# Optimization experiments

Measured on AMD Instinct MI355X. Metric: run time of the kernel, lower is better.

## Reference

```python
import math
import jax, jax.numpy as jnp
from jax import lax
import numpy as np

D_MODEL = 2048
BATCH = 2
SEQ = 4096
DEPTH = 4
DEC_BATCH = 32
DEC_SEQ = 4
PAST_LEN = 16384

HEAD_DIM = 64
N_HEADS_A = D_MODEL // 128
N_KV_A = 4
GROUP_A = N_HEADS_A // N_KV_A
WIDTH_A = N_HEADS_A * HEAD_DIM
KV_WIDTH_A = N_KV_A * HEAD_DIM
WINDOW = 128
N_BUCKETS = 32
MAX_DISTANCE = 128
N_HEADS_B = 4
DK_B = 128
DV_B = 256
WIDTH_BK = N_HEADS_B * DK_B
WIDTH_BV = N_HEADS_B * DV_B
GATE_RANK = 16
GATE_TAU = 16.0
GLA_CHUNK = 16
D_FF = 5632
CONV_W = 3
EPS = 1e-6
SPLITS = (WIDTH_A, KV_WIDTH_A, KV_WIDTH_A, WIDTH_BK, WIDTH_BK, WIDTH_BV, WIDTH_BV, GATE_RANK, D_MODEL, D_MODEL)
IN_COLS = sum(SPLITS)


def rms_norm(x, g):
    xf = x.astype(jnp.float32)
    y = xf * lax.rsqrt(jnp.mean(xf * xf, axis=-1, keepdims=True) + EPS)
    return (y * g.astype(jnp.float32)).astype(x.dtype)


def t5_bucket(d):
    d = jnp.maximum(d, 0)
    max_exact = N_BUCKETS // 2
    df = jnp.maximum(d, 1).astype(jnp.float32)
    large = max_exact + (jnp.log(df / max_exact) / math.log(MAX_DISTANCE / max_exact)
                         * (N_BUCKETS - max_exact)).astype(jnp.int32)
    large = jnp.minimum(large, N_BUCKETS - 1)
    return jnp.where(d < max_exact, d, large)


def window_bias(rel_bias, d):
    bias = jnp.transpose(rel_bias[t5_bucket(d)], (2, 0, 1))
    mask = (d >= 0) & (d < WINDOW)
    return bias, mask


def swa_core(q, k, v, bias, mask, sinks):
    B, N, C = q.shape[:3]
    S = k.shape[2]
    qg = q.reshape(B, N, C, N_KV_A, GROUP_A, HEAD_DIM)
    s = jnp.einsum('bnqkgd,bnskd->bnkgqs', qg, k).astype(jnp.float32) * (HEAD_DIM ** -0.5)
    s = s + bias.reshape(N_KV_A, GROUP_A, C, S).astype(jnp.float32)
    s = jnp.where(mask[None, :, None, None], s, -jnp.inf)
    sink = jnp.broadcast_to(sinks.reshape(N_KV_A, GROUP_A, 1, 1).astype(jnp.float32), s.shape[:-1] + (1,))
    p = jax.nn.softmax(jnp.concatenate([s, sink], axis=-1), axis=-1)[..., :-1]
    o = jnp.einsum('bnkgqs,bnskd->bnqkgd', p.astype(v.dtype), v)
    return o.reshape(B, N, C, WIDTH_A)


def swa_prompt(q, k, v, rel_bias, sinks):
    B, L = q.shape[:2]
    N = L // WINDOW
    qb = q.reshape(B, N, WINDOW, N_HEADS_A, HEAD_DIM)
    kb = k.reshape(B, N, WINDOW, N_KV_A, HEAD_DIM)
    vb = v.reshape(B, N, WINDOW, N_KV_A, HEAD_DIM)
    kband = jnp.concatenate([jnp.concatenate([jnp.zeros_like(kb[:, :1]), kb[:, :-1]], 1), kb], 2)
    vband = jnp.concatenate([jnp.concatenate([jnp.zeros_like(vb[:, :1]), vb[:, :-1]], 1), vb], 2)
    i = jnp.arange(WINDOW)[:, None]
    j = jnp.arange(2 * WINDOW)[None, :]
    bias, m = window_bias(rel_bias, i + WINDOW - j)
    first = (jnp.arange(N) == 0)[:, None, None] & (j < WINDOW)[None]
    mask = m[None] & ~first
    o = swa_core(qb, kband, vband, bias, mask, sinks)
    return o.reshape(B, L, WIDTH_A)


def swa_sample(q, k, v, win_k, win_v, rel_bias, sinks):
    B, T = q.shape[:2]
    R = win_k.shape[1]
    k_all = jnp.concatenate([win_k.astype(k.dtype), k], 1)
    v_all = jnp.concatenate([win_v.astype(v.dtype), v], 1)
    d = jnp.arange(T)[:, None] + R - jnp.arange(R + T)[None, :]
    bias, m = window_bias(rel_bias, d)
    o = swa_core(q[:, None], k_all[:, None], v_all[:, None], bias, m[None], sinks)[:, 0]
    return o, k_all[:, -R:], v_all[:, -R:]


def gla_chunked(q, k, v, g, s0):
    B, L, H = q.shape[:3]
    C = GLA_CHUNK if L % GLA_CHUNK == 0 else L
    N = L // C

    def to_chunks(t):
        return t.reshape(B, N, C, H, t.shape[-1]).transpose(1, 0, 3, 2, 4).astype(jnp.float32)

    qc, kc, vc, gc = to_chunks(q), to_chunks(k), to_chunks(v), to_chunks(g)
    b = jnp.cumsum(gc, axis=3)
    tri = jnp.arange(C)[:, None] >= jnp.arange(C)[None, :]
    decay = jnp.exp(jnp.where(tri[:, :, None], b[..., :, None, :] - b[..., None, :, :], -jnp.inf))
    a_intra = jnp.einsum('nbhid,nbhjd,nbhijd->nbhij', qc, kc, decay)
    o_intra = jnp.einsum('nbhij,nbhje->nbhie', a_intra, vc)
    b_last = b[..., -1:, :]
    q_inter = qc * jnp.exp(b)
    k_state = kc * jnp.exp(b_last - b)
    decay_last = jnp.exp(b_last[..., 0, :])

    def step(S, xs):
        qi, ks, vv, dl = xs
        o = jnp.einsum('bhid,bhde->bhie', qi, S)
        S = dl[..., None] * S + jnp.einsum('bhjd,bhje->bhde', ks, vv)
        return S, o

    s_fin, o_inter = lax.scan(step, s0.astype(jnp.float32), (q_inter, k_state, vc, decay_last))
    o = (o_intra + o_inter).transpose(1, 0, 3, 2, 4).reshape(B, L, H, v.shape[-1])
    return o.astype(v.dtype), s_fin


def block(x, win_k, win_v, s0, conv0, rel_bias,
          ln1, w_in, ln_q, ln_k, sinks, w_gk2, b_gk, ln_o, w_oa, w_ob, w_out,
          ln2, w_up, w_conv, b_conv, w_down):
    B, L, _ = x.shape
    h = rms_norm(x, ln1)
    proj = h @ w_in
    offs = np.cumsum(SPLITS)[:-1].tolist()
    qa, ka, va, qb, kb, vb, rb, gk_lr, ga, gb = jnp.split(proj, offs, axis=-1)
    qa = rms_norm(qa.reshape(B, L, N_HEADS_A, HEAD_DIM), ln_q)
    ka = rms_norm(ka.reshape(B, L, N_KV_A, HEAD_DIM), ln_k)
    va = va.reshape(B, L, N_KV_A, HEAD_DIM)
    if win_k is None:
        oa = swa_prompt(qa, ka, va, rel_bias, sinks)
        new_k, new_v = ka[:, -WINDOW:], va[:, -WINDOW:]
    else:
        oa, new_k, new_v = swa_sample(qa, ka, va, win_k, win_v, rel_bias, sinks)
    g = jax.nn.log_sigmoid((gk_lr @ w_gk2 + b_gk).astype(jnp.float32)) / GATE_TAU
    ob, s_new = gla_chunked(qb.reshape(B, L, N_HEADS_B, DK_B) * (DK_B ** -0.5),
                            kb.reshape(B, L, N_HEADS_B, DK_B),
                            vb.reshape(B, L, N_HEADS_B, DV_B),
                            g.reshape(B, L, N_HEADS_B, DK_B), s0)
    ob = rms_norm(ob, ln_o).reshape(B, L, WIDTH_BV) * jax.nn.silu(rb)
    mix = jax.nn.sigmoid(ga) * (oa @ w_oa) + jax.nn.sigmoid(gb) * (ob @ w_ob)
    x = x + mix @ w_out
    u = rms_norm(x, ln2) @ w_up
    up = jnp.concatenate([conv0.astype(u.dtype), u], 1)
    uc = sum(w_conv[i] * up[:, i:i + L] for i in range(CONV_W)) + b_conv
    val, gate = jnp.split(uc, 2, axis=-1)
    x = x + (jax.nn.gelu(gate) * val) @ w_down
    new_conv = up[:, -(CONV_W - 1):]
    return x, new_k, new_v, s_new.astype(x.dtype), new_conv


def setup_inputs(seed: int = 0) -> dict:
    key = jax.random.key(seed)
    ks = jax.random.split(key, 32)
    f = jnp.float32
    nrm = lambda k, shape, scale: jax.random.normal(k, shape, f) * scale
    gain = lambda k, shape: 1.0 + 0.01 * jax.random.normal(k, shape, f)
    return {
        "x_prompt": nrm(ks[0], (BATCH, SEQ, D_MODEL), 1.0),
        "x_sample": nrm(ks[1], (DEC_BATCH, DEC_SEQ, D_MODEL), 1.0),
        "cache_win_k": nrm(ks[2], (DEPTH, DEC_BATCH, min(WINDOW, PAST_LEN), N_KV_A, HEAD_DIM), 1.0),
        "cache_win_v": nrm(ks[3], (DEPTH, DEC_BATCH, min(WINDOW, PAST_LEN), N_KV_A, HEAD_DIM), 1.0),
        "state_gla": nrm(ks[4], (DEPTH, DEC_BATCH, N_HEADS_B, DK_B, DV_B), 2.0),
        "state_conv": nrm(ks[5], (DEPTH, DEC_BATCH, CONV_W - 1, 2 * D_FF), 1.0),
        "rel_bias": nrm(ks[6], (N_BUCKETS, N_HEADS_A), 0.5),
        "ln1": gain(ks[7], (DEPTH, D_MODEL)),
        "w_in": nrm(ks[8], (DEPTH, D_MODEL, IN_COLS), D_MODEL ** -0.5),
        "ln_q": gain(ks[9], (DEPTH, HEAD_DIM)),
        "ln_k": gain(ks[10], (DEPTH, HEAD_DIM)),
        "sinks": nrm(ks[11], (DEPTH, N_HEADS_A), 0.5),
        "w_gk2": nrm(ks[12], (DEPTH, GATE_RANK, WIDTH_BK), GATE_RANK ** -0.5),
        "b_gk": nrm(ks[13], (DEPTH, WIDTH_BK), 0.01),
        "ln_o": gain(ks[14], (DEPTH, DV_B)),
        "w_oa": nrm(ks[15], (DEPTH, WIDTH_A, D_MODEL), WIDTH_A ** -0.5),
        "w_ob": nrm(ks[16], (DEPTH, WIDTH_BV, D_MODEL), WIDTH_BV ** -0.5),
        "w_out": nrm(ks[17], (DEPTH, D_MODEL, D_MODEL), D_MODEL ** -0.5),
        "ln2": gain(ks[18], (DEPTH, D_MODEL)),
        "w_up": nrm(ks[19], (DEPTH, D_MODEL, 2 * D_FF), D_MODEL ** -0.5),
        "w_conv": nrm(ks[20], (DEPTH, CONV_W, 2 * D_FF), CONV_W ** -0.5),
        "b_conv": nrm(ks[21], (DEPTH, 2 * D_FF), 0.01),
        "w_down": nrm(ks[22], (DEPTH, D_FF, D_MODEL), D_FF ** -0.5),
    }


def reference(x_prompt, x_sample, cache_win_k, cache_win_v, state_gla, state_conv, rel_bias,
              ln1, w_in, ln_q, ln_k, sinks, w_gk2, b_gk, ln_o, w_oa, w_ob, w_out,
              ln2, w_up, w_conv, b_conv, w_down):
    xp, xs = x_prompt, x_sample
    Bp = x_prompt.shape[0]
    kp, vp, gp, cp = [], [], [], []
    ksm, vsm, gsm, csm = [], [], [], []
    for l in range(DEPTH):
        lw = (ln1[l], w_in[l], ln_q[l], ln_k[l], sinks[l], w_gk2[l], b_gk[l], ln_o[l],
              w_oa[l], w_ob[l], w_out[l], ln2[l], w_up[l], w_conv[l], b_conv[l], w_down[l])
        s0_p = jnp.zeros((Bp, N_HEADS_B, DK_B, DV_B), jnp.float32)
        c0_p = jnp.zeros((Bp, CONV_W - 1, 2 * D_FF), xp.dtype)
        xp, nk, nv, ng, nc = block(xp, None, None, s0_p, c0_p, rel_bias, *lw)
        kp.append(nk); vp.append(nv); gp.append(ng); cp.append(nc)
        xs, nk, nv, ng, nc = block(xs, cache_win_k[l], cache_win_v[l], state_gla[l], state_conv[l], rel_bias, *lw)
        ksm.append(nk); vsm.append(nv); gsm.append(ng); csm.append(nc)
    return (xp, xs,
            jnp.stack(kp), jnp.stack(vp), jnp.stack(gp), jnp.stack(cp),
            jnp.stack(ksm), jnp.stack(vsm), jnp.stack(gsm), jnp.stack(csm))
```

## Files before the change

kernel.hip:

```cpp
#include <hip/hip_runtime.h>
#include <cstdio>
#include <cstdint>
__device__ __forceinline__ int ltid() { int t = threadIdx.x; asm volatile("" : "+v"(t)); return t; }
__device__ __forceinline__ int lbid() { int t = blockIdx.x; asm volatile("" : "+s"(t)); return t; }
template <int CTRL> __device__ __forceinline__ float dppf(float v) { return __builtin_bit_cast(float, __builtin_amdgcn_update_dpp(0, __builtin_bit_cast(int, v), CTRL, 0xf, 0xf, true)); }
__device__ __forceinline__ float red8_sum(float v) { v += dppf<0xB1>(v); v += dppf<0x4E>(v); v += dppf<0x141>(v); return v; }
__device__ __forceinline__ float red16_sum(float v) { v = red8_sum(v); v += dppf<0x140>(v); return v; }
__device__ __forceinline__ float red16_max(float v) { v = fmaxf(v, dppf<0xB1>(v)); v = fmaxf(v, dppf<0x4E>(v)); v = fmaxf(v, dppf<0x141>(v)); v = fmaxf(v, dppf<0x140>(v)); return v; }
__device__ __forceinline__ float xrows_sum(float v) {
    const unsigned a = __builtin_bit_cast(unsigned, v);
    const auto r = __builtin_amdgcn_permlane16_swap(a, a, false, false);
    unsigned r0 = r[0], r1 = r[1]; asm volatile("" : "+v"(r0), "+v"(r1));
    v = __builtin_bit_cast(float, r0) + __builtin_bit_cast(float, r1);
    const unsigned c = __builtin_bit_cast(unsigned, v);
    const auto q = __builtin_amdgcn_permlane32_swap(c, c, false, false);
    unsigned q0 = q[0], q1 = q[1]; asm volatile("" : "+v"(q0), "+v"(q1));
    return __builtin_bit_cast(float, q0) + __builtin_bit_cast(float, q1);
}
__device__ __forceinline__ float xrows_max(float v) {
    const unsigned a = __builtin_bit_cast(unsigned, v);
    const auto r = __builtin_amdgcn_permlane16_swap(a, a, false, false);
    unsigned r0 = r[0], r1 = r[1]; asm volatile("" : "+v"(r0), "+v"(r1));
    v = fmaxf(__builtin_bit_cast(float, r0), __builtin_bit_cast(float, r1));
    const unsigned c = __builtin_bit_cast(unsigned, v);
// ... 833 lines not shown
#pragma unroll 1
        for (int tt = 0; tt < nts; ++tt) {
            const float ve = VV[tt * 256 + e];
            float o = 0.f;
#pragma unroll
            for (int q4 = 0; q4 < 16; ++q4) {
                const f32x4 a4 = *(const LAS f32x4*)(AL + tt * 128 + dh * 64 + 4 * q4), k4 = *(const LAS f32x4*)(KK + tt * 128 + dh * 64 + 4 * q4);
                S[4 * q4 + 0] = a4.x * S[4 * q4 + 0] + k4.x * ve; S[4 * q4 + 1] = a4.y * S[4 * q4 + 1] + k4.y * ve;
                S[4 * q4 + 2] = a4.z * S[4 * q4 + 2] + k4.z * ve; S[4 * q4 + 3] = a4.w * S[4 * q4 + 3] + k4.w * ve;
                if (OUTC) { const f32x4 c4 = *(const LAS f32x4*)(QQ + tt * 128 + dh * 64 + 4 * q4);
                    o += c4.x * S[4 * q4 + 0] + c4.y * S[4 * q4 + 1] + c4.z * S[4 * q4 + 2] + c4.w * S[4 * q4 + 3]; }
            }
            if (OUTC) OBF[(dh * 16 + tt) * 256 + e] = o;
        }
        __syncthreads();
        if (OUTC) {
#pragma unroll 1
            for (int s2 = 0; s2 < 2; ++s2) {
                const int tt = 2 * wave + s2;
                if (tt < nts) {
                    const size_t row = rowbase + t0 + tt;
                    const f32x4 oa = *(const LAS f32x4*)(OBF + tt * 256 + 4 * lane), ob = *(const LAS f32x4*)(OBF + (16 + tt) * 256 + 4 * lane);
                    const f32x4 o4 = oa + ob;
                    const float ss = wave_sum((o4.x * o4.x + o4.y * o4.y) + (o4.z * o4.z + o4.w * o4.w));
                    const float r = rsqrtf(ss * (1.0f / 256.0f) + EPS);
                    const f32x4 gn = *(const f32x4*)(ln_o + l * 256 + 4 * lane);
                    const v2u rw = *(const v2u*)(PROJ + row * NIN + C_RB + h * 256 + 4 * lane);
                    const float r0 = bfl(rw.x), r1 = bfh(rw.x), r2 = bfl(rw.y), r3 = bfh(rw.y);
                    v2u w; w.x = pk2(o4.x * r * gn.x * r0 * sigm(r0), o4.y * r * gn.y * r1 * sigm(r1)); w.y = pk2(o4.z * r * gn.z * r2 * sigm(r2), o4.w * r * gn.w * r3 * sigm(r3));
                    *(v2u*)(OB + row * 2048 + h * 256 + 4 * lane) = w;
                }
            }
            __syncthreads();
        }
    }
    if (Sout) {
#pragma unroll
        for (int i = 0; i < 64; ++i) Sout[(size_t)(dh * 64 + i) * 256 + e] = S[i];
    }
    if (!OUTC) {
        GS[tg * 128 + d] = gacc;
        __syncthreads();
        if (tid < 128) DLout[tid] = __expf(GS[tid] + GS[128 + tid] + GS[256 + tid] + GS[384 + tid]);
        __syncthreads();
    }
}
constexpr int GA_GK = 0, GA_TOT = 8192, GA_DL = 10240, GA_KT = 12288, GA_VT = 47104;
constexpr int GC_QL = 0, GC_KL = 34816, GC_VT = 69632;
__device__ __forceinline__ void gla_stage_vt(LAS unsigned char* vt, const bf16* vsrc  , int lane) {
#pragma unroll
    for (int it = 0; it < 8; ++it) {
        const int tok = it * 16 + (lane >> 2), ch = lane & 3;
        const v4u w = *(const v4u*)(vsrc + (size_t)tok * NIN + ch * 8);
        const unsigned ww[4] = {w.x, w.y, w.z, w.w};
#pragma unroll
        for (int e = 0; e < 4; ++e) { *(LAS bf16*)(vt + ((ch * 8 + 2 * e) * 136 + tok) * 2) = (bf16)(ww[e] & 0xffffu); *(LAS bf16*)(vt + ((ch * 8 + 2 * e + 1) * 136 + tok) * 2) = (bf16)(ww[e] >> 16); }
    }
}
__device__ __forceinline__ void gla_a_unit(LAS unsigned char* lds, int l, int h, size_t rowbase, const bf16* PROJ, const float* GK, const float* w_gk2, const float* b_gk, bf16* QT, bf16* KT, float* UT, float* DLout) {
    const int tid = ltid(), lane = tid & 63, wave = tid >> 6, d = tid & 127, seg = tid >> 7, lr = lane & 15, g = lane >> 4;
    LAS float* GKL = (LAS float*)(lds + GA_GK); LAS float* TOT = (LAS float*)(lds + GA_TOT); LAS float* DLL = (LAS float*)(lds + GA_DL);
    LAS unsigned char* KTL = lds + GA_KT; LAS unsigned char* VTW = lds + GA_VT + wave * 8704;
    *(LAS f32x4*)(GKL + tid * 4) = *(const f32x4*)(GK + rowbase * 16 + tid * 4);
    gla_stage_vt(VTW, PROJ + rowbase * NIN + C_VB + h * 256 + 32 * wave, lane);
    bf16 kraw[32], qraw[32];
#pragma unroll
    for (int ti = 0; ti < 32; ++ti) { const bf16* pp = PROJ + (rowbase + seg * 32 + ti) * NIN + h * 128 + d; kraw[ti] = pp[C_KB]; qraw[ti] = pp[C_QB]; }
    float wg[16];
#pragma unroll
    for (int r = 0; r < 16; ++r) wg[r] = w_gk2[((size_t)l * 16 + r) * 512 + h * 128 + d];
    const float bg = b_gk[l * 512 + h * 128 + d];
    __syncthreads();
    float gv[32]; float run = 0.f;
#pragma unroll
    for (int i = 0; i < 32; ++i) {
        const LAS f32x4* gp = (const LAS f32x4*)(GKL + (seg * 32 + i) * 16);
        const f32x4 k0 = gp[0], k1 = gp[1], k2 = gp[2], k3 = gp[3];
        float x = bg;
        x += k0.x * wg[0] + k0.y * wg[1] + k0.z * wg[2] + k0.w * wg[3]; x += k1.x * wg[4] + k1.y * wg[5] + k1.z * wg[6] + k1.w * wg[7];
        x += k2.x * wg[8] + k2.y * wg[9] + k2.z * wg[10] + k2.w * wg[11]; x += k3.x * wg[12] + k3.y * wg[13] + k3.z * wg[14] + k3.w * wg[15];
        run += logsig(x) * (1.0f / 16.0f); gv[i] = run;
    }
    TOT[seg * 128 + d] = run;
    __syncthreads();
    const float t0 = TOT[d], t1 = TOT[128 + d], t2 = TOT[256 + d], t3 = TOT[384 + d];
    const float off = seg == 0 ? 0.f : (seg == 1 ? t0 : (seg == 2 ? t0 + t1 : t0 + t1 + t2));
    if (seg == 0) { const float pd = __expf(((t0 + t1) + t2) + t3); DLL[d] = pd; DLout[d] = pd; }
    const size_t prow = rowbase + seg * 32;
#pragma unroll
    for (int i8 = 0; i8 < 4; ++i8) {
        float kt[8];
#pragma unroll
        for (int i = 0; i < 8; ++i) {
            const int ti = i8 * 8 + i; const float bb = off + gv[ti];
            const float kq = bf1(kraw[ti]), qq = bf1(qraw[ti]);
            kt[i] = kq * __expf(-bb);
            const float qt = qq * 0.08838834764831845f * __expf(bb);
            KT[(prow + ti) * 512 + h * 128 + d] = f2bf(kt[i]); QT[(prow + ti) * 512 + h * 128 + d] = f2bf(qt);
        }
        v4u w; w.x = pk2(kt[0], kt[1]); w.y = pk2(kt[2], kt[3]); w.z = pk2(kt[4], kt[5]); w.w = pk2(kt[6], kt[7]);
        *(LAS v4u*)(KTL + d * 272 + (seg * 32 + i8 * 8) * 2) = w;
    }
    __syncthreads();
    f32x4 acc[2][8];
#pragma unroll
    for (int mt = 0; mt < 2; ++mt)
#pragma unroll
        for (int nt = 0; nt < 8; ++nt) acc[mt][nt] = (f32x4){0.f, 0.f, 0.f, 0.f};
#pragma unroll
    for (int ks = 0; ks < 4; ++ks) {
        const v4u a0 = *(const LAS v4u*)(VTW + lr * 272 + (32 * ks + 8 * g) * 2), a1 = *(const LAS v4u*)(VTW + (16 + lr) * 272 + (32 * ks + 8 * g) * 2);
#pragma unroll
        for (int nt = 0; nt < 8; ++nt) {
            const v4u bf = *(const LAS v4u*)(KTL + (16 * nt + lr) * 272 + (32 * ks + 8 * g) * 2);
            acc[0][nt] = __builtin_amdgcn_mfma_f32_16x16x32_bf16(as_frag(bf), as_frag(a0), acc[0][nt], 0, 0, 0);
            acc[1][nt] = __builtin_amdgcn_mfma_f32_16x16x32_bf16(as_frag(bf), as_frag(a1), acc[1][nt], 0, 0, 0);
        }
    }
#pragma unroll
    for (int nt = 0; nt < 8; ++nt) { const f32x4 dl = *(const LAS f32x4*)(DLL + 16 * nt + 4 * g);
#pragma unroll
        for (int mt = 0; mt < 2; ++mt) *(f32x4*)(UT + (size_t)(32 * wave + 16 * mt + lr) * 128 + 16 * nt + 4 * g) = acc[mt][nt] * dl; }
    __syncthreads();
}
__device__ __forceinline__ void gla_scan2(int l, const float* GU, const float* GDL, bf16* GS, float* outG) {
    for (int blk = lbid(); blk < 8 * 256 * 64 / 512; blk += gridDim.x) {
        const int bh = blk >> 5; const unsigned rem = (unsigned)((blk & 31) * 512 + ltid()), e = rem >> 6, d2 = (rem & 63u) * 2u;
        const unsigned vo = e * 128u + d2;
        const float* gu = GU + (size_t)bh * NCH * 32768; const float* gd = GDL + (size_t)bh * NCH * 128; bf16* gs = GS + (size_t)bh * NCH * 32768;
        float s0 = 0.f, s1 = 0.f;
        float2 uu[NCH], dl[NCH];
#pragma unroll
        for (int i = 0; i < NCH; ++i) { uu[i] = *(const float2*)(gu + (size_t)i * 32768 + vo); dl[i] = *(const float2*)(gd + i * 128 + d2); }
#pragma unroll
        for (int i = 0; i < NCH; ++i) { *(unsigned*)(gs + (size_t)i * 32768 + vo) = pk2(s0, s1); s0 = dl[i].x * s0 + uu[i].x; s1 = dl[i].y * s1 + uu[i].y; }
        float* op = outG + ((size_t)(l * 8 + bh)) * 32768 + (size_t)d2 * 256 + e;
        op[0] = s0; op[256] = s1;
    }
}
__device__ __forceinline__ void gla_c_unit(LAS unsigned char* lds, int l, int h, size_t rowbase, const bf16* PROJ, const bf16* QT, const bf16* KT, const bf16* ST, const float* ln_o, bf16* OB) {
    const int tid = ltid(), lane = tid & 63, wave = tid >> 6, lr = lane & 15, g = lane >> 4;
    LAS unsigned char* QL = lds + GC_QL; LAS unsigned char* KL = lds + GC_KL; LAS unsigned char* VTW = lds + GC_VT + wave * 8704;
#pragma unroll
    for (int it = 0; it < 4; ++it) { const int idx = it * 512 + tid, row = idx >> 4, ch = idx & 15;
        *(LAS v4u*)(QL + row * 272 + ch * 16) = *(const v4u*)(QT + (rowbase + row) * 512 + h * 128 + ch * 8);
        *(LAS v4u*)(KL + row * 272 + ch * 16) = *(const v4u*)(KT + (rowbase + row) * 512 + h * 128 + ch * 8); }
    gla_stage_vt(VTW, PROJ + rowbase * NIN + C_VB + h * 256 + 32 * wave, lane);
    v4u sA[2][4];
#pragma unroll
    for (int mt = 0; mt < 2; ++mt)
#pragma unroll
        for (int ks = 0; ks < 4; ++ks) sA[mt][ks] = *(const v4u*)(ST + (size_t)(32 * wave + 16 * mt + lr) * 128 + 32 * ks + 8 * g);
    __syncthreads();
    f32x4 acc[2][8];
#pragma unroll
    for (int mi = 0; mi < 8; ++mi) {
        v4u qB[4];
#pragma unroll
        for (int ks = 0; ks < 4; ++ks) qB[ks] = *(const LAS v4u*)(QL + (16 * mi + lr) * 272 + (32 * ks + 8 * g) * 2);
        v2u pk[8];
#pragma unroll
        for (int nj = 0; nj < 8; ++nj) {
            if (nj <= mi) {
                f32x4 pt = {0.f, 0.f, 0.f, 0.f};
#pragma unroll
                for (int ks = 0; ks < 4; ++ks) { const v4u kA = *(const LAS v4u*)(KL + (16 * nj + lr) * 272 + (32 * ks + 8 * g) * 2);
                    pt = __builtin_amdgcn_mfma_f32_16x16x32_bf16(as_frag(kA), as_frag(qB[ks]), pt, 0, 0, 0); }
                if (nj == mi) {
#pragma unroll
                    for (int r = 0; r < 4; ++r) pt[r] = (4 * g + r <= lr) ? pt[r] : 0.f;
                }
                pk[nj].x = pk2(pt[0], pt[1]); pk[nj].y = pk2(pt[2], pt[3]);
            } else { pk[nj].x = 0u; pk[nj].y = 0u; }
        }
        f32x4 a0 = {0.f, 0.f, 0.f, 0.f}, a1 = {0.f, 0.f, 0.f, 0.f};
#pragma unroll
        for (int kj = 0; kj < 4; ++kj) {
            if (2 * kj <= mi) {
                v4u bfr; bfr.x = pk[2 * kj].x; bfr.y = pk[2 * kj].y; bfr.z = pk[2 * kj + 1].x; bfr.w = pk[2 * kj + 1].y;
                const v2u lo0 = *(const LAS v2u*)(VTW + lr * 272 + (32 * kj + 4 * g) * 2), hi0 = *(const LAS v2u*)(VTW + lr * 272 + (32 * kj + 16 + 4 * g) * 2);
                const v2u lo1 = *(const LAS v2u*)(VTW + (16 + lr) * 272 + (32 * kj + 4 * g) * 2), hi1 = *(const LAS v2u*)(VTW + (16 + lr) * 272 + (32 * kj + 16 + 4 * g) * 2);
                v4u f0; f0.x = lo0.x; f0.y = lo0.y; f0.z = hi0.x; f0.w = hi0.y;
                v4u f1; f1.x = lo1.x; f1.y = lo1.y; f1.z = hi1.x; f1.w = hi1.y;
                a0 = __builtin_amdgcn_mfma_f32_16x16x32_bf16(as_frag(f0), as_frag(bfr), a0, 0, 0, 0);
                a1 = __builtin_amdgcn_mfma_f32_16x16x32_bf16(as_frag(f1), as_frag(bfr), a1, 0, 0, 0);
            }
        }
#pragma unroll
        for (int ks = 0; ks < 4; ++ks) {
            a0 = __builtin_amdgcn_mfma_f32_16x16x32_bf16(as_frag(sA[0][ks]), as_frag(qB[ks]), a0, 0, 0, 0);
            a1 = __builtin_amdgcn_mfma_f32_16x16x32_bf16(as_frag(sA[1][ks]), as_frag(qB[ks]), a1, 0, 0, 0);
        }
        acc[0][mi] = a0; acc[1][mi] = a1;
        __builtin_amdgcn_sched_barrier(0);
    }
    v2u rbv[16];
#pragma unroll
    for (int t = 0; t < 16; ++t) rbv[t] = *(const v2u*)(PROJ + (rowbase + wave * 16 + t) * NIN + C_RB + h * 256 + 4 * lane);
    __syncthreads();
    LAS float* OL = (LAS float*)lds;
#pragma unroll
    for (int mi = 0; mi < 8; ++mi)
#pragma unroll
        for (int mt = 0; mt < 2; ++mt) *(LAS f32x4*)(OL + (16 * mi + lr) * 260 + 32 * wave + 16 * mt + 4 * g) = acc[mt][mi];
    __syncthreads();
    const f32x4 gn = *(const f32x4*)(ln_o + l * 256 + 4 * lane);
#pragma unroll
    for (int t = 0; t < 16; ++t) {
        const int tok = wave * 16 + t; const size_t row = rowbase + tok;
        const f32x4 o4 = *(const LAS f32x4*)(OL + tok * 260 + 4 * lane);
        const float ss = wave_sum((o4.x * o4.x + o4.y * o4.y) + (o4.z * o4.z + o4.w * o4.w));
        const float r = rsqrtf(ss * (1.0f / 256.0f) + EPS);
        const v2u rw = rbv[t];
        const float r0 = bfl(rw.x), r1 = bfh(rw.x), r2 = bfl(rw.y), r3 = bfh(rw.y);
        v2u w; w.x = pk2(o4.x * r * gn.x * r0 * sigm(r0), o4.y * r * gn.y * r1 * sigm(r1)); w.y = pk2(o4.z * r * gn.z * r2 * sigm(r2), o4.w * r * gn.w * r3 * sigm(r3));
        *(v2u*)(OB + row * 2048 + h * 256 + 4 * lane) = w;
    }
    __syncthreads();
}
__device__ __forceinline__ void gla_scan(int l, float* GU, const float* GDL, float* outG) {
    for (int idx = lbid() * 512 + ltid(); idx < 8 * 32768; idx += gridDim.x * 512) {
        const int bh = idx >> 15, de = idx & 32767, d = de >> 8;
        float S = 0.f;
#pragma unroll 1
        for (int c0 = 0; c0 < NCH; c0 += 8) {
            float uu[8], dl[8];
#pragma unroll
            for (int i = 0; i < 8; ++i) { uu[i] = GU[((size_t)(bh * NCH + c0 + i)) * 32768 + de]; dl[i] = GDL[(bh * NCH + c0 + i) * 128 + d]; }
#pragma unroll
            for (int i = 0; i < 8; ++i) { GU[((size_t)(bh * NCH + c0 + i)) * 32768 + de] = S; S = dl[i] * S + uu[i]; }
        }
        outG[((size_t)(l * 8 + bh)) * 32768 + de] = S;
    }
}
__device__ __forceinline__ float gelu_tanh(float x) { const float z = 1.5957691216057308f * (x + 0.044715f * x * x * x); return x * __builtin_amdgcn_rcpf(1.0f + __expf(-z)); }
__device__ __forceinline__ void phase_conv(int l, const bf16* U, const float* state_conv, const float* w_conv, const float* b_conv, bf16* ACT, float* outCP, float* outCS, int seg0, int nseg) {
    constexpr int NCG = DFF / 8;
    const int per = (nseg * NCG + (int)gridDim.x - 1) / (int)gridDim.x;
    for (int k = ltid() - 256; k >= 0 && k < per; k += 256) {
        const int idx = lbid() * per + k; if (idx >= nseg * NCG) break;
        const int seg = seg0 + idx / NCG, cg = idx % NCG, j0 = cg * 8;
        float wv[3][8], wgt[3][8], bv[8], bgt[8];
#pragma unroll
        for (int i = 0; i < 3; ++i) { const float* wp = w_conv + ((size_t)l * 3 + i) * NUP + j0;
            const f32x4 a = *(const f32x4*)wp, b4 = *(const f32x4*)(wp + 4), c = *(const f32x4*)(wp + DFF), d4 = *(const f32x4*)(wp + DFF + 4);
            wv[i][0] = a.x; wv[i][1] = a.y; wv[i][2] = a.z; wv[i][3] = a.w; wv[i][4] = b4.x; wv[i][5] = b4.y; wv[i][6] = b4.z; wv[i][7] = b4.w;
            wgt[i][0] = c.x; wgt[i][1] = c.y; wgt[i][2] = c.z; wgt[i][3] = c.w; wgt[i][4] = d4.x; wgt[i][5] = d4.y; wgt[i][6] = d4.z; wgt[i][7] = d4.w; }
        { const float* bp = b_conv + (size_t)l * NUP + j0; const f32x4 a = *(const f32x4*)bp, b4 = *(const f32x4*)(bp + 4), c = *(const f32x4*)(bp + DFF), d4 = *(const f32x4*)(bp + DFF + 4);
            bv[0] = a.x; bv[1] = a.y; bv[2] = a.z; bv[3] = a.w; bv[4] = b4.x; bv[5] = b4.y; bv[6] = b4.z; bv[7] = b4.w;
            bgt[0] = c.x; bgt[1] = c.y; bgt[2] = c.z; bgt[3] = c.w; bgt[4] = d4.x; bgt[5] = d4.y; bgt[6] = d4.z; bgt[7] = d4.w; }
        float p2v[8], p1v[8], p2g[8], p1g[8];
        size_t rowb; int ntok; float* outp = nullptr; int out_t0 = 0;
        if (seg < 256) {
            const int b = seg >> 7, t0 = (seg & 127) * 32; rowb = (size_t)b * SEQ + t0; ntok = 32;
            if (t0 == 0) {
#pragma unroll
                for (int e = 0; e < 8; ++e) { p2v[e] = 0.f; p1v[e] = 0.f; p2g[e] = 0.f; p1g[e] = 0.f; }
            } else {
                const v4u a = *(const v4u*)(U + (rowb - 2) * NUP + j0), b4 = *(const v4u*)(U + (rowb - 2) * NUP + DFF + j0), c = *(const v4u*)(U + (rowb - 1) * NUP + j0), d4 = *(const v4u*)(U + (rowb - 1) * NUP + DFF + j0);
                p2v[0] = bfl(a.x); p2v[1] = bfh(a.x); p2v[2] = bfl(a.y); p2v[3] = bfh(a.y); p2v[4] = bfl(a.z); p2v[5] = bfh(a.z); p2v[6] = bfl(a.w); p2v[7] = bfh(a.w);
                p2g[0] = bfl(b4.x); p2g[1] = bfh(b4.x); p2g[2] = bfl(b4.y); p2g[3] = bfh(b4.y); p2g[4] = bfl(b4.z); p2g[5] = bfh(b4.z); p2g[6] = bfl(b4.w); p2g[7] = bfh(b4.w);
                p1v[0] = bfl(c.x); p1v[1] = bfh(c.x); p1v[2] = bfl(c.y); p1v[3] = bfh(c.y); p1v[4] = bfl(c.z); p1v[5] = bfh(c.z); p1v[6] = bfl(c.w); p1v[7] = bfh(c.w);
                p1g[0] = bfl(d4.x); p1g[1] = bfh(d4.x); p1g[2] = bfl(d4.y); p1g[3] = bfh(d4.y); p1g[4] = bfl(d4.z); p1g[5] = bfh(d4.z); p1g[6] = bfl(d4.w); p1g[7] = bfh(d4.w);
            }
            if (t0 == SEQ - 32) { outp = outCP + ((size_t)(l * 2 + b) * 2) * NUP + j0; out_t0 = 30; }
        } else {
            const int b = seg - 256; rowb = (size_t)MP + b * 4; ntok = 4;
            const float* sp = state_conv + ((size_t)(l * 32 + b) * 2) * NUP + j0;
#pragma unroll
            for (int e = 0; e < 8; ++e) { p2v[e] = sp[e]; p2g[e] = sp[DFF + e]; p1v[e] = sp[NUP + e]; p1g[e] = sp[NUP + DFF + e]; }
            outp = outCS + ((size_t)(l * 32 + b) * 2) * NUP + j0; out_t0 = 2;
        }
#pragma unroll 1
        for (int t0 = 0; t0 < ntok; t0 += 4) {
            v4u la[4], lb[4];
#pragma unroll
            for (int i = 0; i < 4; ++i) { la[i] = *(const v4u*)(U + (rowb + t0 + i) * NUP + j0); lb[i] = *(const v4u*)(U + (rowb + t0 + i) * NUP + DFF + j0); }
#pragma unroll
            for (int i = 0; i < 4; ++i) {
                const int t = t0 + i; const v4u a = la[i], b4 = lb[i];
                const float cv[8] = {bfl(a.x), bfh(a.x), bfl(a.y), bfh(a.y), bfl(a.z), bfh(a.z), bfl(a.w), bfh(a.w)};
                const float cg2[8] = {bfl(b4.x), bfh(b4.x), bfl(b4.y), bfh(b4.y), bfl(b4.z), bfh(b4.z), bfl(b4.w), bfh(b4.w)};
                float act[8];
#pragma unroll
                for (int e = 0; e < 8; ++e) {
                    const float vc = wv[0][e] * p2v[e] + wv[1][e] * p1v[e] + wv[2][e] * cv[e] + bv[e];
                    const float gc = wgt[0][e] * p2g[e] + wgt[1][e] * p1g[e] + wgt[2][e] * cg2[e] + bgt[e];
                    act[e] = gelu_tanh(gc) * vc;
                    p2v[e] = p1v[e]; p1v[e] = cv[e]; p2g[e] = p1g[e]; p1g[e] = cg2[e];
                }
                v4u w; w.x = pk2(act[0], act[1]); w.y = pk2(act[2], act[3]); w.z = pk2(act[4], act[5]); w.w = pk2(act[6], act[7]);
                *(v4u*)(ACT + (rowb + t) * DFF + j0) = w;
                if (outp && t >= out_t0) { float* op = outp + (size_t)(t - out_t0) * NUP;
                    *(f32x4*)op = (f32x4){cv[0], cv[1], cv[2], cv[3]}; *(f32x4*)(op + 4) = (f32x4){cv[4], cv[5], cv[6], cv[7]};
                    *(f32x4*)(op + DFF) = (f32x4){cg2[0], cg2[1], cg2[2], cg2[3]}; *(f32x4*)(op + DFF + 4) = (f32x4){cg2[4], cg2[5], cg2[6], cg2[7]}; }
            }
        }
    }
}
__device__ __forceinline__ void phase_convfix(int l, const float* RAWB, const float* w_conv, const float* b_conv, bf16* ACT, float* outCP) {
    for (int grp = lbid() + (int)gridDim.x * (ltid() >> 4); grp < 32 * 44 && ltid() < 96; grp += (int)gridDim.x * 6) {
        const int idx = grp * 16 + (ltid() & 15);
        const int cg = idx & 15, pn = (idx >> 4) % 44, pm = idx / (16 * 44), c0 = 8 * cg, j0 = 128 * pn + c0;
        const float* rb = RAWB + ((size_t)(pm * 44 + pn) * 4) * 256;
        float r0v[8], r1v[8], r0g[8], r1g[8], p2v[8], p1v[8], p2g[8], p1g[8];
#pragma unroll
        for (int e = 0; e < 8; ++e) { r0v[e] = rb[c0 + e]; r0g[e] = rb[128 + c0 + e]; r1v[e] = rb[256 + c0 + e]; r1g[e] = rb[256 + 128 + c0 + e]; }
        if ((pm & 15) == 0) {
#pragma unroll
            for (int e = 0; e < 8; ++e) { p2v[e] = 0.f; p1v[e] = 0.f; p2g[e] = 0.f; p1g[e] = 0.f; }
        } else { const float* pb = RAWB + ((size_t)((pm - 1) * 44 + pn) * 4 + 2) * 256;
#pragma unroll
            for (int e = 0; e < 8; ++e) { p2v[e] = pb[c0 + e]; p2g[e] = pb[128 + c0 + e]; p1v[e] = pb[256 + c0 + e]; p1g[e] = pb[256 + 128 + c0 + e]; }
        }
        float a0[8], a1[8];
#pragma unroll
        for (int e = 0; e < 8; ++e) {
            const float w0v = w_conv[((size_t)l * 3 + 0) * NUP + j0 + e], w1v = w_conv[((size_t)l * 3 + 1) * NUP + j0 + e], w2v = w_conv[((size_t)l * 3 + 2) * NUP + j0 + e], bv = b_conv[(size_t)l * NUP + j0 + e];
            const float w0g = w_conv[((size_t)l * 3 + 0) * NUP + DFF + j0 + e], w1g = w_conv[((size_t)l * 3 + 1) * NUP + DFF + j0 + e], w2g = w_conv[((size_t)l * 3 + 2) * NUP + DFF + j0 + e], bg = b_conv[(size_t)l * NUP + DFF + j0 + e];
            a0[e] = gelu_tanh(w0g * p2g[e] + w1g * p1g[e] + w2g * r0g[e] + bg) * (w0v * p2v[e] + w1v * p1v[e] + w2v * r0v[e] + bv);
            a1[e] = gelu_tanh(w0g * p1g[e] + w1g * r0g[e] + w2g * r1g[e] + bg) * (w0v * p1v[e] + w1v * r0v[e] + w2v * r1v[e] + bv);
        }
        v4u w; w.x = pk2(a0[0], a0[1]); w.y = pk2(a0[2], a0[3]); w.z = pk2(a0[4], a0[5]); w.w = pk2(a0[6], a0[7]);
        *(v4u*)(ACT + (size_t)(256 * pm) * DFF + j0) = w;
        w.x = pk2(a1[0], a1[1]); w.y = pk2(a1[2], a1[3]); w.z = pk2(a1[4], a1[5]); w.w = pk2(a1[6], a1[7]);
        *(v4u*)(ACT + (size_t)(256 * pm + 1) * DFF + j0) = w;
        if ((pm & 15) == 15) { const int b = pm >> 4; float* op = outCP + ((size_t)(l * 2 + b) * 2) * NUP + j0;
#pragma unroll
            for (int e = 0; e < 8; ++e) { op[e] = rb[2 * 256 + c0 + e]; op[DFF + e] = rb[2 * 256 + 128 + c0 + e]; op[NUP + e] = rb[3 * 256 + c0 + e]; op[NUP + DFF + e] = rb[3 * 256 + 128 + c0 + e]; } }
    }
}
constexpr int SK_PITCH = 528, SK_BUF = 64 * SK_PITCH;
#define SK_LOAD(s_) do { _Pragma("unroll") for (int j = 0; j < 4; ++j) st[j] = *(const v4u*)(A + (size_t)(rb + 8 * j + (gl >> 5)) * lda + kh * KH + (s_) * 256 + 8 * (gl & 31)); \
                         _Pragma("unroll") for (int j = 0; j < 4; ++j) st[4 + j] = *(const v4u*)(Wt + (size_t)(cb + 8 * j + (gl >> 5)) * ldb + kh * KH + (s_) * 256 + 8 * (gl & 31)); } while (0)
#define SK_STORE(b_) do { _Pragma("unroll") for (int j = 0; j < 8; ++j) *(LAS v4u*)(lds + ((b_) * 2 + kh) * SK_BUF + (8 * j + (gl >> 5)) * SK_PITCH + (gl & 31) * 16) = st[j]; } while (0)
__device__ __forceinline__ f32x4 skinny_acc(LAS unsigned char* lds, const bf16* A, int lda, const bf16* Wt, int ldb, int K, int rb, int cb, f32x4 acc) {
    const int tid = ltid(), lane = tid & 63, wave = tid >> 6, lr = lane & 15, g = lane >> 4, mt = wave & 1, nt = (wave >> 1) & 1, kh = wave >> 2, gl = tid & 255;
    const int KH = K >> 1, ns = KH >> 8;
    v4u st[8];
    SK_LOAD(0); SK_STORE(0);
    __syncthreads();
#pragma unroll 1
    for (int s2 = 0; s2 < ns; ++s2) {
        const bool more = s2 + 1 < ns;
        if (more) SK_LOAD(s2 + 1);
        const LAS unsigned char* ab = lds + ((s2 & 1) * 2 + kh) * SK_BUF + (16 * mt + lr) * SK_PITCH + g * 16;
        const LAS unsigned char* bb = lds + ((s2 & 1) * 2 + kh) * SK_BUF + (32 + 16 * nt + lr) * SK_PITCH + g * 16;
// ... 198 lines not shown
```

Before: 4.516 ms.

## Distribute GLA intra-chunk score tiles across waves and share via LDS

Previously every wave recomputed all 36 lower-triangular 16x16 Q·K^T score tiles of the chunk, which duplicated work eight times over. Each wave now computes at most 5 of those tiles, with the tile index mapped to a (mi, nj) pair. The packed bf16 results overwrite the K staging buffer in LDS, with zero tiles filling the diagonal pairs. The P·V loop then reads full 16x32 P fragments from LDS and contiguous V^T fragments. This adds two barriers and LDS traffic, and drops the per-iteration sched_barrier.

```diff
diff --git a/kernel.hip b/kernel.hip
--- a/kernel.hip
+++ b/kernel.hip
@@ -1009,38 +1009,47 @@
 #pragma unroll
         for (int ks = 0; ks < 4; ++ks) sA[mt][ks] = *(const v4u*)(ST + (size_t)(32 * wave + 16 * mt + lr) * 128 + 32 * ks + 8 * g);
     __syncthreads();
+    v2u pkt[5];
+#pragma unroll
+    for (int k = 0; k < 5; ++k) {
+        const int t = __builtin_amdgcn_readfirstlane(wave + 8 * k);
+        pkt[k].x = 0u; pkt[k].y = 0u;
+        if (t < 36) {
+            const int mi = (t >= 1) + (t >= 3) + (t >= 6) + (t >= 10) + (t >= 15) + (t >= 21) + (t >= 28), nj = t - ((mi * (mi + 1)) >> 1);
+            f32x4 pt = {0.f, 0.f, 0.f, 0.f};
+#pragma unroll
+            for (int ks = 0; ks < 4; ++ks) { const v4u kA = *(const LAS v4u*)(KL + (16 * nj + lr) * 272 + (32 * ks + 8 * g) * 2), qq = *(const LAS v4u*)(QL + (16 * mi + lr) * 272 + (32 * ks + 8 * g) * 2);
+                pt = __builtin_amdgcn_mfma_f32_16x16x32_bf16(as_frag(kA), as_frag(qq), pt, 0, 0, 0); }
+            if (nj == mi) {
+#pragma unroll
+                for (int r = 0; r < 4; ++r) pt[r] = (4 * g + r <= lr) ? pt[r] : 0.f;
+            }
+            pkt[k].x = pk2(pt[0], pt[1]); pkt[k].y = pk2(pt[2], pt[3]);
+        }
+    }
+    __syncthreads();
+#pragma unroll
+    for (int k = 0; k < 5; ++k) {
+        const int t = __builtin_amdgcn_readfirstlane(wave + 8 * k);
+        int mi, nj;
+        if (t < 36) { mi = (t >= 1) + (t >= 3) + (t >= 6) + (t >= 10) + (t >= 15) + (t >= 21) + (t >= 28); nj = t - ((mi * (mi + 1)) >> 1); } else { mi = 2 * (t - 36); nj = mi + 1; }
+        *(LAS v2u*)(KL + (16 * mi + lr) * 272 + (16 * nj + 4 * g) * 2) = pkt[k];
+    }
+    __syncthreads();
     f32x4 acc[2][8];
 #pragma unroll
     for (int mi = 0; mi < 8; ++mi) {
         v4u qB[4];
 #pragma unroll
         for (int ks = 0; ks < 4; ++ks) qB[ks] = *(const LAS v4u*)(QL + (16 * mi + lr) * 272 + (32 * ks + 8 * g) * 2);
-        v2u pk[8];
-#pragma unroll
-        for (int nj = 0; nj < 8; ++nj) {
-            if (nj <= mi) {
-                f32x4 pt = {0.f, 0.f, 0.f, 0.f};
-#pragma unroll
-                for (int ks = 0; ks < 4; ++ks) { const v4u kA = *(const LAS v4u*)(KL + (16 * nj + lr) * 272 + (32 * ks + 8 * g) * 2);
-                    pt = __builtin_amdgcn_mfma_f32_16x16x32_bf16(as_frag(kA), as_frag(qB[ks]), pt, 0, 0, 0); }
-                if (nj == mi) {
-#pragma unroll
-                    for (int r = 0; r < 4; ++r) pt[r] = (4 * g + r <= lr) ? pt[r] : 0.f;
-                }
-                pk[nj].x = pk2(pt[0], pt[1]); pk[nj].y = pk2(pt[2], pt[3]);
-            } else { pk[nj].x = 0u; pk[nj].y = 0u; }
-        }
         f32x4 a0 = {0.f, 0.f, 0.f, 0.f}, a1 = {0.f, 0.f, 0.f, 0.f};
 #pragma unroll
         for (int kj = 0; kj < 4; ++kj) {
             if (2 * kj <= mi) {
-                v4u bfr; bfr.x = pk[2 * kj].x; bfr.y = pk[2 * kj].y; bfr.z = pk[2 * kj + 1].x; bfr.w = pk[2 * kj + 1].y;
-                const v2u lo0 = *(const LAS v2u*)(VTW + lr * 272 + (32 * kj + 4 * g) * 2), hi0 = *(const LAS v2u*)(VTW + lr * 272 + (32 * kj + 16 + 4 * g) * 2);
-                const v2u lo1 = *(const LAS v2u*)(VTW + (16 + lr) * 272 + (32 * kj + 4 * g) * 2), hi1 = *(const LAS v2u*)(VTW + (16 + lr) * 272 + (32 * kj + 16 + 4 * g) * 2);
-                v4u f0; f0.x = lo0.x; f0.y = lo0.y; f0.z = hi0.x; f0.w = hi0.y;
-                v4u f1; f1.x = lo1.x; f1.y = lo1.y; f1.z = hi1.x; f1.w = hi1.y;
-                a0 = __builtin_amdgcn_mfma_f32_16x16x32_bf16(as_frag(f0), as_frag(bfr), a0, 0, 0, 0);
-                a1 = __builtin_amdgcn_mfma_f32_16x16x32_bf16(as_frag(f1), as_frag(bfr), a1, 0, 0, 0);
+                const v4u pf = *(const LAS v4u*)(KL + (16 * mi + lr) * 272 + (32 * kj + 8 * g) * 2);
+                const v4u f0 = *(const LAS v4u*)(VTW + lr * 272 + (32 * kj + 8 * g) * 2), f1 = *(const LAS v4u*)(VTW + (16 + lr) * 272 + (32 * kj + 8 * g) * 2);
+                a0 = __builtin_amdgcn_mfma_f32_16x16x32_bf16(as_frag(f0), as_frag(pf), a0, 0, 0, 0);
+                a1 = __builtin_amdgcn_mfma_f32_16x16x32_bf16(as_frag(f1), as_frag(pf), a1, 0, 0, 0);
             }
         }
 #pragma unroll
@@ -1049,7 +1058,6 @@
             a1 = __builtin_amdgcn_mfma_f32_16x16x32_bf16(as_frag(sA[1][ks]), as_frag(qB[ks]), a1, 0, 0, 0);
         }
         acc[0][mi] = a0; acc[1][mi] = a1;
-        __builtin_amdgcn_sched_barrier(0);
     }
     v2u rbv[16];
 #pragma unroll
```

Result: no change. 4.498 ms (-0.4%).
